# Optimization experiments

Measured on AMD Instinct MI355X. Metric: run time of the kernel, lower is better.

The kernel has to match this reference:

```python
import jax
import jax.numpy as jnp
from jax import lax

D_MODEL = 1024
BATCH = 2
SEQ = 8192
DEPTH = 2

GRID_W = 64
CTX_LEN = 256
EPS = 1e-6
D_FF = 4 * D_MODEL
N_MOD = 6

NA_HEADS = 8
NA_HEAD_DIM = D_MODEL // 16
NA_WIDTH = NA_HEADS * NA_HEAD_DIM
NA_KH = 8
NA_KW = 16

LRU_WIDTH = D_MODEL // 2
LRU_HEADS = 8
LRU_BLOCK = LRU_WIDTH // LRU_HEADS
LRU_CONV = 4
LRU_C = 8.0

GLA_HEADS = 4
GLA_DK = D_MODEL // 16
GLA_DV = D_MODEL // 8
GLA_KEY = GLA_HEADS * GLA_DK
GLA_VAL = GLA_HEADS * GLA_DV
GLA_RANK = 16
GLA_TAU = 16.0
GLA_CHUNK = 64

GQA_HEADS = 8
GQA_KV_HEADS = 2
GQA_HEAD_DIM = D_MODEL // 16
GQA_Q = GQA_HEADS * GQA_HEAD_DIM
GQA_KV = GQA_KV_HEADS * GQA_HEAD_DIM
Q_BLOCK = 128
ROPE_THETA = 10000.0

EVEN_IN = 3 * NA_WIDTH + 2 * LRU_WIDTH
EVEN_SPLITS = (NA_WIDTH, 2 * NA_WIDTH, 3 * NA_WIDTH, 3 * NA_WIDTH + LRU_WIDTH)
ODD_IN = 2 * GLA_KEY + 2 * GLA_VAL + 2 * GLA_RANK + GQA_Q + 2 * GQA_KV
ODD_SPLITS = (GLA_KEY, 2 * GLA_KEY, 2 * GLA_KEY + GLA_VAL, 2 * GLA_KEY + 2 * GLA_VAL,
              2 * GLA_KEY + 2 * GLA_VAL + 2 * GLA_RANK,
              2 * GLA_KEY + 2 * GLA_VAL + 2 * GLA_RANK + GQA_Q,
              2 * GLA_KEY + 2 * GLA_VAL + 2 * GLA_RANK + GQA_Q + GQA_KV)


F32 = jnp.float32


def rms_norm(x, w):
    xf = x.astype(F32)
    y = xf * lax.rsqrt(jnp.mean(xf * xf, axis=-1, keepdims=True) + EPS)
    return (y * w.astype(F32)).astype(x.dtype)


def modulate(x, shift, scale):
    return x * (1.0 + scale) + shift


def _split_heads(t, n_heads):
    return t.reshape(*t.shape[:-1], n_heads, t.shape[-1] // n_heads)


def _flip(t, direction):
    return t[:, ::-1] if direction else t


def squared_relu_mlp(u, w1, w2):
    return jnp.square(jax.nn.relu(u @ w1)) @ w2


def _rope_1d(x, pos):
    f = x.shape[-1] // 2
    inv = ROPE_THETA ** (-jnp.arange(f, dtype=F32) / f)
    ang = pos.astype(F32)[:, None] * inv[None, :]
    cos = jnp.cos(ang)[None, :, None, :]
    sin = jnp.sin(ang)[None, :, None, :]
    x1 = x[..., :f].astype(F32)
    x2 = x[..., f:].astype(F32)
    return jnp.concatenate([x1 * cos - x2 * sin, x2 * cos + x1 * sin], axis=-1)


def rope_2d(x, pos_row, pos_col):
    half = x.shape[-1] // 2
    return jnp.concatenate([_rope_1d(x[..., :half], pos_row),
                            _rope_1d(x[..., half:], pos_col)], axis=-1).astype(x.dtype)


def neighbourhood_attention(q_c, k_c, v_c, q_l, k_l, v_l, rpb, need_ctx):
    bsz, s, h, dh = q_l.shape
    rows = s // GRID_W
    kh = min(NA_KH, rows)
    scale = dh ** -0.5
    kg = k_l.reshape(bsz, rows, GRID_W, h, dh)
    vg = v_l.reshape(bsz, rows, GRID_W, h, dh)
    cols = jnp.arange(GRID_W)
    col_start = jnp.clip(cols - NA_KW // 2, 0, GRID_W - NA_KW)
    col_valid = (cols[None, :] >= col_start[:, None]) & (cols[None, :] < col_start[:, None] + NA_KW)
    d_col = jnp.clip(cols[None, :] - cols[:, None], 1 - NA_KW, NA_KW - 1) + (NA_KW - 1)

    def row_block(args):
        q_row, r = args
        start = jnp.clip(r - kh // 2, 0, rows - kh)
        k_rows = lax.dynamic_slice_in_dim(kg, start, kh, axis=1)
        v_rows = lax.dynamic_slice_in_dim(vg, start, kh, axis=1)
        d_row = start + jnp.arange(kh) - r + (NA_KH - 1)
        bias = rpb[:, d_row[None, :, None], d_col[:, None, :]]
        s_loc = jnp.einsum('bwhd,bkvhd->bhwkv', q_row, k_rows).astype(F32) * scale + bias.astype(F32)
        s_loc = jnp.where(col_valid[:, None, :], s_loc, -jnp.inf)
        s_ctx = jnp.einsum('bwhd,bchd->bhwc', q_row, k_c).astype(F32) * scale
        n_loc = kh * GRID_W
        p = jax.nn.softmax(jnp.concatenate([s_loc.reshape(bsz, h, GRID_W, n_loc), s_ctx], axis=-1), axis=-1)
        p = p.astype(v_l.dtype)
        p_loc = p[..., :n_loc].reshape(bsz, h, GRID_W, kh, GRID_W)
        return (jnp.einsum('bhwkv,bkvhd->bwhd', p_loc, v_rows)
                + jnp.einsum('bhwc,bchd->bwhd', p[..., n_loc:], v_c))

    q_rows = jnp.moveaxis(q_l.reshape(bsz, rows, GRID_W, h, dh), 1, 0)
    o = lax.map(row_block, (q_rows, jnp.arange(rows)))
    o_l = jnp.moveaxis(o, 0, 1).reshape(bsz, s, h * dh)
    o_c = None
    if need_ctx:
        sc = jnp.einsum('bqhd,bkhd->bhqk', q_c, k_c).astype(F32) * scale
        pc = jax.nn.softmax(sc, axis=-1).astype(v_c.dtype)
        o_c = jnp.einsum('bhqk,bkhd->bqhd', pc, v_c).reshape(bsz, q_c.shape[1], h * dh)
    return o_c, o_l


def depthwise_conv_centred(x, w, b):
    k, ch = w.shape
    y = lax.conv_general_dilated(x, w[:, None, :].astype(x.dtype), window_strides=(1,),
                                 padding=[(k // 2, k - 1 - k // 2)],
                                 dimension_numbers=('NWC', 'WIO', 'NWC'),
                                 feature_group_count=ch)
    return y + b


def rglru_gates(x, wa, ba, wx, bx, lam):
    bsz, t, ch = x.shape
    xb = x.reshape(bsz, t, LRU_HEADS, LRU_BLOCK)
    r = jax.nn.sigmoid((jnp.einsum('bthi,hij->bthj', xb, wa).reshape(bsz, t, ch) + ba).astype(F32))
    i = jax.nn.sigmoid((jnp.einsum('bthi,hij->bthj', xb, wx).reshape(bsz, t, ch) + bx).astype(F32))
    log_a = -LRU_C * r * jax.nn.softplus(-lam.astype(F32))
    a = jnp.exp(log_a)
    b = jnp.sqrt(-jnp.expm1(2.0 * log_a)) * (i * x.astype(F32))
    return a, b


def linear_recurrence(a, b, h0):
    b = b.at[:, 0].add(a[:, 0] * h0)

    def combine(left, right):
        a_l, b_l = left
        a_r, b_r = right
        return a_l * a_r, a_r * b_l + b_r

    _, h = lax.associative_scan(combine, (a, b), axis=1)
    return h


def rglru_mixer(x_c, g_c, x_l, g_l, conv_w, conv_b, wa, ba, wx, bx, lam, need_ctx):
    xc = depthwise_conv_centred(x_c, conv_w, conv_b)
    xl = depthwise_conv_centred(x_l, conv_w, conv_b)
    bsz = x_l.shape[0]
    ys_c, ys_l = [], []
    for d in range(2):
        a_c, b_c = rglru_gates(_flip(xc, d), wa[d], ba[d], wx[d], bx[d], lam[d])
        h_c = linear_recurrence(a_c, b_c, jnp.zeros((bsz, LRU_WIDTH), F32))
        a_l, b_l = rglru_gates(_flip(xl, d), wa[d], ba[d], wx[d], bx[d], lam[d])
        h_l = linear_recurrence(a_l, b_l, h_c[:, -1])
        ys_c.append(_flip(h_c, d))
        ys_l.append(_flip(h_l, d))
    out_l = (ys_l[0] + ys_l[1]).astype(x_l.dtype) * jax.nn.gelu(g_l)
    out_c = (ys_c[0] + ys_c[1]).astype(x_c.dtype) * jax.nn.gelu(g_c) if need_ctx else None
    return out_c, out_l


def even_mixer(u_c, u_l, w_in, rpb, conv_w, conv_b, wa, ba, wx, bx, lam, w_out, need_ctx):
    qc, kc, vc, xc, gc = jnp.split(u_c @ w_in, EVEN_SPLITS, axis=-1)
    ql, kl, vl, xl, gl = jnp.split(u_l @ w_in, EVEN_SPLITS, axis=-1)
    hs = lambda t: _split_heads(t, NA_HEADS)
    na_c, na_l = neighbourhood_attention(hs(qc), hs(kc), hs(vc), hs(ql), hs(kl), hs(vl), rpb, need_ctx)
    lru_c, lru_l = rglru_mixer(xc, gc, xl, gl, conv_w, conv_b, wa, ba, wx, bx, lam, need_ctx)
    y_l = jnp.concatenate([na_l, lru_l], axis=-1) @ w_out
    y_c = jnp.concatenate([na_c, lru_c], axis=-1) @ w_out if need_ctx else None
    return y_c, y_l


def gla_chunked(q, k, v, log_a, s0):
    bsz, t, h, dk = q.shape
    dv = v.shape[-1]
    n = t // GLA_CHUNK
    rs = lambda z: z.reshape(bsz, n, GLA_CHUNK, h, z.shape[-1]).transpose(1, 0, 3, 2, 4)
    q, k, v, g = rs(q), rs(k), rs(v), rs(log_a)
    b = jnp.cumsum(g, axis=3)
    b_last = b[..., -1:, :]
    q_in = q * jnp.exp(b)
    k_in = k * jnp.exp(-b)
    mask = jnp.tril(jnp.ones((GLA_CHUNK, GLA_CHUNK), dtype=bool))
    att = jnp.where(mask, jnp.einsum('nbhtd,nbhsd->nbhts', q_in, k_in), 0.0)
    o_intra = jnp.einsum('nbhts,nbhsv->nbhtv', att, v)
    u = jnp.einsum('nbhsd,nbhsv->nbhdv', k * jnp.exp(b_last - b), v)
    decay = jnp.exp(b_last[..., 0, :])

    def step(state, inp):
        dec, u_c = inp
        return dec[..., None] * state + u_c, state

    s_final, s_prev = lax.scan(step, s0, (decay, u))
    o = o_intra + jnp.einsum('nbhtd,nbhdv->nbhtv', q_in, s_prev)
    return o.transpose(1, 0, 3, 2, 4).reshape(bsz, t, h, dv), s_final


def gla_mixer(zc, zl, wa2, ba, norm_w, need_ctx):
    def prep(z, d):
        q, k, v, _, lr = z
        qf = _split_heads(q, GLA_HEADS).astype(F32) * (GLA_DK ** -0.5)
        kf = _split_heads(k, GLA_HEADS).astype(F32)
        vf = _split_heads(v, GLA_HEADS).astype(F32)
        lr_d = lr[..., d * GLA_RANK:(d + 1) * GLA_RANK]
        log_a = jax.nn.log_sigmoid((lr_d @ wa2[d] + ba[d]).astype(F32)) / GLA_TAU
        log_a = _split_heads(log_a, GLA_HEADS)
        return _flip(qf, d), _flip(kf, d), _flip(vf, d), _flip(log_a, d)

    bsz = zl[0].shape[0]
    outs_c, outs_l = [], []
    for d in range(2):
        s0 = jnp.zeros((bsz, GLA_HEADS, GLA_DK, GLA_DV), F32)
        o_c, s_ctx = gla_chunked(*prep(zc, d), s0)
        o_l, _ = gla_chunked(*prep(zl, d), s_ctx)
        outs_c.append(_flip(o_c, d))
        outs_l.append(_flip(o_l, d))

    def finish(o, gate):
        o = rms_norm(o.astype(gate.dtype), norm_w) * jax.nn.silu(_split_heads(gate, GLA_HEADS))
        return o.reshape(*o.shape[:-2], GLA_VAL)

    y_l = finish(outs_l[0] + outs_l[1], zl[3])
    y_c = finish(outs_c[0] + outs_c[1], zc[3]) if need_ctx else None
    return y_c, y_l


def gqa_mixer(zc, zl, q_norm_w, k_norm_w, pos_row, pos_col, need_ctx):
    group = GQA_HEADS // GQA_KV_HEADS
    scale = GQA_HEAD_DIM ** -0.5

    def heads(z):
        q, k, v = z
        q = rms_norm(_split_heads(q, GQA_HEADS), q_norm_w)
        k = rms_norm(_split_heads(k, GQA_KV_HEADS), k_norm_w)
        return q, k, _split_heads(v, GQA_KV_HEADS)

    qc, kc, vc = heads(zc)
    ql, kl, vl = heads(zl)
    ql = rope_2d(ql, pos_row, pos_col)
    kl = rope_2d(kl, pos_row, pos_col)
    bsz, s = ql.shape[:2]
    k_all = jnp.concatenate([kc, kl], axis=1)
    v_all = jnp.concatenate([vc, vl], axis=1)
# ... rest of the reference not shown
```

## Files before the change

### kernel.hip

```cpp
#include <hip/hip_runtime.h>
#include <hip/hip_cooperative_groups.h>
#include <hip/hip_fp16.h>
#include <cstdio>
#include <cstdint>
namespace cg = cooperative_groups;

#ifndef MEGA
#define MEGA 1
#endif
#ifndef REPMASK
#define REPMASK 0
#endif

typedef unsigned short bf16_t;
typedef short bf16x8 __attribute__((ext_vector_type(8)));
typedef short s16x4 __attribute__((ext_vector_type(4)));
typedef float f32x4 __attribute__((ext_vector_type(4)));
typedef float f32x16 __attribute__((ext_vector_type(16)));
typedef unsigned u32x4 __attribute__((ext_vector_type(4)));
typedef unsigned u32x2 __attribute__((ext_vector_type(2)));

constexpr int DM = 1024, NB = 2, SEQ = 8192, CTX = 256, PP = SEQ + CTX, NR = NB * PP;
constexpr float EPS = 1e-6f;
constexpr float LOG2E = 1.4426950408889634f;
// ... 9 lines not shown
constexpr size_t WS_WINE = WS_WFF2 + 2ull * 4096 * 1024 * 2;
constexpr size_t WS_WOUTE = WS_WINE + 2560ull * 1024 * 2;
constexpr size_t WS_WINO = WS_WOUTE + 1024ull * 1024 * 2;
constexpr size_t WS_WOUTO = WS_WINO + 2560ull * 1024 * 2;
constexpr size_t WS_WLRU = WS_WOUTO + 1024ull * 1024 * 2;
constexpr size_t WS_MOD = WS_WLRU + 2048ull * 64 * 2;
constexpr size_t WS_ROPE = WS_MOD + 2ull * 3 * 6144 * 4;
constexpr size_t WS_SP = WS_ROPE + 128ull * 16 * 8;
constexpr size_t WS_HC = WS_SP + 2ull * 512 * 4;
constexpr size_t WS_U = WS_HC + 512ull * 1024 * 4;
constexpr size_t WS_REG = WS_U + (size_t)NR * 1024 * 2;
constexpr size_t R0_Q = WS_REG;
constexpr size_t R0_K = R0_Q + (size_t)NR * 512 * 2;
constexpr size_t R0_VT = R0_K + (size_t)NR * 512 * 2;
constexpr size_t R0_XL = R0_VT + (size_t)NR * 512 * 2;
constexpr size_t R0_GG = R0_XL + (size_t)NR * 512 * 2;
constexpr size_t R0_XC = R0_GG + (size_t)NR * 512 * 2;
constexpr size_t R0_AB = R0_XC + (size_t)NR * 512 * 2;
constexpr size_t R0_SUM = R0_AB + 2ull * NR * 512 * 4;
constexpr size_t R0_END = R0_SUM + 2ull * 2 * 132 * 512 * 8;
constexpr size_t R_FF = WS_REG;
constexpr size_t RFF_END = R_FF + (size_t)NR * 4096 * 2;
constexpr size_t R1_GQ = WS_REG;
constexpr size_t R1_GK = R1_GQ + (size_t)NR * 256 * 2;
constexpr size_t R1_GV = R1_GK + (size_t)NR * 256 * 2;
constexpr size_t R1_GG = R1_GV + (size_t)NR * 512 * 2;
constexpr size_t R1_LR = R1_GG + (size_t)NR * 512 * 2;
constexpr size_t R1_QG = R1_LR + (size_t)NR * 32 * 4;
constexpr size_t R1_KG = R1_QG + (size_t)NR * 512 * 2;
constexpr size_t R1_VTG = R1_KG + (size_t)NR * 128 * 2;
constexpr size_t R1_UC = R1_VTG + (size_t)NR * 128 * 2;
constexpr size_t R1_DEC = R1_UC + 16ull * 132 * 8192 * 4;
constexpr size_t R1_END = R1_DEC + 16ull * 132 * 64 * 4;
constexpr size_t WS_BAR = 268435456ull - 16384ull;
constexpr size_t WS_NEED0 = (R0_END > RFF_END ? (R0_END > R1_END ? R0_END : R1_END) : (RFF_END > R1_END ? RFF_END : R1_END));
static_assert(WS_NEED0 <= WS_BAR, "workspace overlay runs into the barrier words");
constexpr size_t WS_NEED = 268435456ull;

struct Params {
    const float *x, *c, *ctx, *c_ctx, *norm1_w, *norm2_w, *w_mod, *b_mod, *w_ff1, *w_ff2;
    const float *w_in_even, *na_rpb, *lru_conv_w, *lru_conv_b, *lru_wa, *lru_ba, *lru_wx, *lru_bx, *lru_lambda, *w_out_even;
    const float *w_in_odd, *gla_wa2, *gla_ba, *gla_norm_w, *gqa_q_norm_w, *gqa_k_norm_w, *w_out_odd, *final_norm_w;
    float* out;
    unsigned char* ws;
    int ph_lo, ph_hi;
};

__device__ __forceinline__ unsigned f2bf(float f) { unsigned u = __float_as_uint(f); u += 0x7fffu + ((u >> 16) & 1u); return u >> 16; }
typedef float f32x2_t __attribute__((ext_vector_type(2)));
typedef __bf16 bf16x2_t __attribute__((ext_vector_type(2)));
__device__ __forceinline__ unsigned pack2(float a, float b) { const f32x2_t v = {a, b}; const bf16x2_t r = __builtin_convertvector(v, bf16x2_t); return __builtin_bit_cast(unsigned, r); }
__device__ __forceinline__ float bf2f(unsigned h) { return __uint_as_float(h << 16); }
__device__ __forceinline__ float bflo(unsigned w) { return __uint_as_float(w << 16); }
__device__ __forceinline__ float bfhi(unsigned w) { return __uint_as_float(w & 0xffff0000u); }
__device__ __forceinline__ float sigmoidf_(float z) { return __builtin_amdgcn_rcpf(1.f + __expf(-z)); }
__device__ __forceinline__ float wave_sum(float v) {
#pragma unroll
    for (int o = 32; o > 0; o >>= 1) v += __shfl_xor(v, o);
    return v;
}
__device__ __forceinline__ int clampi(int v, int lo, int hi) { return v < lo ? lo : (v > hi ? hi : v); }

__host__ __device__ __forceinline__ int phys2log(int P) { const int t = P >> 8, q = P & 255, bj = q >> 7, wc = (q >> 5) & 3, r = q & 31; return (t << 8) + 64 * wc + 32 * bj + r; }
__device__ __forceinline__ void tr_job(float* tile, const float* __restrict__ src, int Nsrc, bf16_t* __restrict__ dst, int K, int Ndst, int mode) {
    const int tid = VT;
    const int nkt = K >> 6, ntiles = (Ndst >> 6) * nkt;
    for (int t = VB; t < ntiles; t += NVB) {
        const int n0 = (t / nkt) << 6, k0 = (t % nkt) << 6;
// ... 27 lines not shown
            const float* w = p.w_mod + (size_t)l * 1024 * 6144 + n0 + col;
            float a0 = 0.f, a1 = 0.f, a2 = 0.f;
#pragma unroll 8
            for (int k = kg * 256; k < kg * 256 + 256; ++k) { const float wv = w[(size_t)k * 6144]; a0 += sv[k] * wv; a1 += sv[1024 + k] * wv; a2 += sv[2048 + k] * wv; }
            red[(kg * 3 + 0) * 64 + col] = a0; red[(kg * 3 + 1) * 64 + col] = a1; red[(kg * 3 + 2) * 64 + col] = a2;
            __syncthreads();
            if (tid < 192) { const int j = tid >> 6, cc = tid & 63;
                const float s = red[(0 * 3 + j) * 64 + cc] + red[(1 * 3 + j) * 64 + cc] + red[(2 * 3 + j) * 64 + cc] + red[(3 * 3 + j) * 64 + cc];
                MOD[(l * 3 + j) * 6144 + n0 + cc] = s + p.b_mod[l * 6144 + n0 + cc]; }
            __syncthreads();
        }
    }
    {
        const int gt = bid * 256 + tid, gn = nblk * 256;
        float2* rope = (float2*)(ws + WS_ROPE);
        for (int i = gt; i < 2048; i += gn) { const int pos = i >> 4, f = i & 15; const float inv = powf(10000.f, -(float)f / 16.f); const float ang = (float)pos * inv; float s, c; sincosf(ang, &s, &c); rope[i] = make_float2(c, s); }
        float* spt = (float*)(ws + WS_SP);
        for (int i = gt; i < 1024; i += gn) spt[i] = log1pf(__expf(-p.lru_lambda[i]));
        bf16_t* wl = (bf16_t*)(ws + WS_WLRU);
        for (int i = gt; i < 2048 * 64; i += gn) { const int n = i >> 6, k = i & 63; const int h = n >> 8, d = (n >> 7) & 1, j = (n & 127) >> 1, g = n & 1;
            const float* W = g ? p.lru_wx : p.lru_wa; wl[i] = (bf16_t)f2bf(W[(((size_t)(d * 8 + h) * 64 + k) * 64) + j]); }
    }
    float* tile = (float*)smem;
    for (int l = 0; l < 2; ++l) {
        tr_job(tile, p.w_ff1 + (size_t)l * 1024 * 4096, 4096, (bf16_t*)(ws + WS_WFF1) + (size_t)l * 4096 * 1024, 1024, 4096, 0);
        tr_job(tile, p.w_ff2 + (size_t)l * 4096 * 1024, 1024, (bf16_t*)(ws + WS_WFF2) + (size_t)l * 4096 * 1024, 4096, 1024, 0);
    }
    tr_job(tile, p.w_in_even, 2560, (bf16_t*)(ws + WS_WINE), 1024, 2560, 0);
    tr_job(tile, p.w_out_even, 1024, (bf16_t*)(ws + WS_WOUTE), 1024, 1024, 0);
    tr_job(tile, p.w_in_odd, 2336, (bf16_t*)(ws + WS_WINO), 1024, 2560, 1);
    tr_job(tile, p.w_out_odd, 1024, (bf16_t*)(ws + WS_WOUTO), 1024, 1024, 0);
}

__device__ __forceinline__ void phase_ln(const float* __restrict__ srcL, const float* __restrict__ srcC, const float* __restrict__ nw, const float* __restrict__ mod, int sh_slot, int sc_slot, bool latent_only, bf16_t* __restrict__ U) {
    const int lane = VT & 63, gw = VB * 4 + (VT >> 6), nwt = NVB * 4;
    const int nrows = latent_only ? NB * SEQ : NR;
    for (int idx = gw; idx < nrows; idx += nwt) {
        int b, pi; if (latent_only) { b = idx >> 13; pi = 256 + (idx & 8191); } else { b = idx / PP; pi = idx - b * PP; }
        const int R = b * PP + pi; const bool isc = pi < 256; const int ms = isc ? 2 : b;
        const float* src = isc ? srcC + (size_t)(b * 256 + pi) * 1024 : srcL + (size_t)(b * 8192 + pi - 256) * 1024;
        f32x4 v[4]; float ss = 0.f;
#pragma unroll
        for (int i = 0; i < 4; ++i) { v[i] = *(const f32x4*)(src + i * 256 + lane * 4); ss += v[i][0] * v[i][0] + v[i][1] * v[i][1] + v[i][2] * v[i][2] + v[i][3] * v[i][3]; }
        ss = wave_sum(ss);
        const float rstd = rsqrtf(ss * (1.f / 1024.f) + EPS);
        const float* sh = mod + ms * 6144 + sh_slot * 1024; const float* sc = mod + ms * 6144 + sc_slot * 1024;
#pragma unroll
        for (int i = 0; i < 4; ++i) { const int n = i * 256 + lane * 4;
            const f32x4 w4 = *(const f32x4*)(nw + n), s4 = *(const f32x4*)(sc + n), h4 = *(const f32x4*)(sh + n);
            const f32x4 y = v[i] * rstd * w4 * (s4 + 1.f) + h4;
            *(u32x2*)(U + (size_t)R * 1024 + n) = (u32x2){pack2(y[0], y[1]), pack2(y[2], y[3])}; }
    }
}

__device__ __forceinline__ void phase_final(const float* __restrict__ fw, float* __restrict__ out) {
    const int lane = VT & 63, gw = VB * 4 + (VT >> 6), nwt = NVB * 4;
    for (int idx = gw; idx < NB * SEQ; idx += nwt) {
        float* row = out + (size_t)idx * 1024;
        f32x4 v[4]; float ss = 0.f;
#pragma unroll
        for (int i = 0; i < 4; ++i) { v[i] = *(const f32x4*)(row + i * 256 + lane * 4); ss += v[i][0] * v[i][0] + v[i][1] * v[i][1] + v[i][2] * v[i][2] + v[i][3] * v[i][3]; }
        ss = wave_sum(ss);
        const float rstd = rsqrtf(ss * (1.f / 1024.f) + EPS);
#pragma unroll
        for (int i = 0; i < 4; ++i) { const int n = i * 256 + lane * 4; const f32x4 w4 = *(const f32x4*)(fw + n); *(f32x4*)(row + n) = v[i] * rstd * w4; }
    }
}

template <class Epi>
__device__ __forceinline__ void gemm128_phase(char* smem, const bf16_t* __restrict__ A, int lda, const bf16_t* __restrict__ WT, int K, int nMt, int nNt, int rowmode, int lru, const Epi& epi) {
    bf16_t* As = (bf16_t*)smem; bf16_t* Bs = As + 128 * 72;
    const int tid = VT, lane = tid & 63, wid = tid >> 6, wm = wid >> 1, wn = wid & 1;
    const int lr = lane & 15, lq = lane >> 4;
    const int ntiles = nMt * nNt;
    for (int tile = VB; tile < ntiles; tile += NVB) {
        const int mt = tile / nNt, nt = tile - mt * nNt;
        const int row0 = rowmode ? ((mt >> 6) * PP + 256 + (mt & 63) * 128) : mt * 128;
        const bf16_t* Ag = A + (size_t)row0 * lda + (lru ? (nt >> 1) * 64 : 0);
        const bf16_t* Bg = WT + (size_t)nt * 128 * K;
        f32x4 acc[4][4];
#pragma unroll
        for (int i = 0; i < 4; ++i)
#pragma unroll
            for (int j = 0; j < 4; ++j) acc[i][j] = (f32x4){0.f, 0.f, 0.f, 0.f};
        u32x4 ra[4], rb[4];
#pragma unroll
        for (int i = 0; i < 4; ++i) { const int c = tid + 256 * i, r = c >> 3, kc = (c & 7) * 8; ra[i] = *(const u32x4*)(Ag + (size_t)r * lda + kc); rb[i] = *(const u32x4*)(Bg + (size_t)r * K + kc); }
        for (int k0 = 0; k0 < K; k0 += 64) {
            __syncthreads();
#pragma unroll
            for (int i = 0; i < 4; ++i) { const int c = tid + 256 * i, r = c >> 3, kc = (c & 7) * 8; *(u32x4*)(As + r * 72 + kc) = ra[i]; *(u32x4*)(Bs + r * 72 + kc) = rb[i]; }
            __syncthreads();
            if (k0 + 64 < K) {
#pragma unroll
                for (int i = 0; i < 4; ++i) { const int c = tid + 256 * i, r = c >> 3, kc = (c & 7) * 8 + k0 + 64; ra[i] = *(const u32x4*)(Ag + (size_t)r * lda + kc); rb[i] = *(const u32x4*)(Bg + (size_t)r * K + kc); }
            }
#pragma unroll
            for (int ks = 0; ks < 2; ++ks) {
                bf16x8 af[4], bfr[4];
#pragma unroll
                for (int i = 0; i < 4; ++i) { af[i] = *(const bf16x8*)(As + (wm * 64 + i * 16 + lr) * 72 + ks * 32 + lq * 8); bfr[i] = *(const bf16x8*)(Bs + (wn * 64 + i * 16 + lr) * 72 + ks * 32 + lq * 8); }
#pragma unroll
                for (int mi = 0; mi < 4; ++mi)
#pragma unroll
                    for (int ni = 0; ni < 4; ++ni) acc[mi][ni] = __builtin_amdgcn_mfma_f32_16x16x32_bf16(bfr[ni], af[mi], acc[mi][ni], 0, 0, 0);
// ... 110 lines not shown
                if (isq) {
#pragma unroll
                    for (int ni = 0; ni < 4; ++ni) { const f32x4 v = y[ni] * (0.125f * LOG2E); *(u32x2*)(Qg + (size_t)R * 512 + (nb - 1536) + ni * 16 + lq * 4) = (u32x2){pack2(v[0], v[1]), pack2(v[2], v[3])}; }
                } else {
#pragma unroll
                    for (int ni = 0; ni < 4; ++ni) { const f32x4 v = y[ni]; *(u32x2*)(Kg + (size_t)R * 128 + (nb - 2048) + ni * 16 + lq * 4) = (u32x2){pack2(v[0], v[1]), pack2(v[2], v[3])}; }
                } }
        } else if (nb < 2304) {
            const int kvh = (nb - 2176) >> 6;
#pragma unroll
            for (int mi = 0; mi < 4; ++mi) { const int R = Rb + mi * 16 + lr; const int b = R / PP, pi = R - b * PP;
#pragma unroll
                for (int ni = 0; ni < 4; ++ni) { bf16_t* vp = VTg + ((size_t)((b * 2 + kvh) * 64 + ni * 16 + lq * 4)) * PP + pi;
#pragma unroll
                    for (int e = 0; e < 4; ++e) vp[(size_t)e * PP] = (bf16_t)f2bf(acc[mi][ni][e]); } }
        } else if (nb == 2304) {
#pragma unroll
            for (int mi = 0; mi < 4; ++mi) { const int R = Rb + mi * 16 + lr;
#pragma unroll
                for (int ni = 0; ni < 2; ++ni) *(f32x4*)(LR + (size_t)R * 32 + ni * 16 + lq * 4) = acc[mi][ni]; }
        }
    }
};

#define ATT_THR 8.0f
__device__ __forceinline__ unsigned cvt_pk_bf16(float lo, float hi) { return pack2(lo, hi); }
__device__ __forceinline__ float vmax3(float a, float b, float c) { float r; asm("v_max3_f32 %0, %1, %2, %3" : "=v"(r) : "v"(a), "v"(b), "v"(c)); return r; }
__device__ __forceinline__ float vadd(float a, float b) { return a + b; }
__device__ __forceinline__ void attn_unit(char* smem, const bf16_t* __restrict__ Qp, int ldq, const bf16_t* __restrict__ Kp, int ldk, const bf16_t* __restrict__ VTp,
                                          bf16_t* __restrict__ Op, int ldo, int ntiles, int mode, int r0, int rs0, const float* __restrict__ rpb_h) {
    bf16_t* Ks = (bf16_t*)smem;
    bf16_t* Vs = Ks + 2 * 64 * 72;
    float* rp = (float*)(Vs + 2 * 64 * 72);
    const int tid = threadIdx.x, lane = tid & 63, w = tid >> 6, l31 = lane & 31, lh = lane >> 5;
    if (mode == 1) { for (int i = tid; i < 465; i += 512) rp[i] = rpb_h[i] * LOG2E; }
    bf16x8 qf[4];
    { const bf16_t* q = Qp + (size_t)(w * 32 + l31) * ldq + lh * 8;
#pragma unroll
        for (int ks = 0; ks < 4; ++ks) qf[ks] = *(const bf16x8*)(q + ks * 16); }
    f32x16 ot[2], negm;
#pragma unroll
    for (int i = 0; i < 16; ++i) { ot[0][i] = 0.f; ot[1][i] = 0.f; negm[i] = 0.f; }
    float l = 0.f;
    u32x4 rk, rv;
    const int sr = tid >> 3, scc = (tid & 7) * 8;
#define ATT_GLOAD(t_) do { const int t__ = (t_); const int pos__ = (mode == 1) ? (t__ < 4 ? t__ * 64 : 256 + (rs0 + t__ - 4) * 64) : t__ * 64; \
        rk = *(const u32x4*)(Kp + (size_t)(pos__ + sr) * ldk + scc); rv = *(const u32x4*)(VTp + (size_t)sr * PP + pos__ + scc); } while (0)
#define ATT_SSTORE(buf_) do { *(u32x4*)(Ks + (buf_) * 64 * 72 + sr * 72 + scc) = rk; *(u32x4*)(Vs + (buf_) * 64 * 72 + sr * 72 + scc) = rv; } while (0)
    ATT_GLOAD(0); ATT_SSTORE(0); __syncthreads();
    for (int t = 0; t < ntiles; ++t) {
        if (t + 1 < ntiles) ATT_GLOAD(t + 1);
        const bf16_t* ks_ = Ks + (t & 1) * 64 * 72; const bf16_t* vs_ = Vs + (t & 1) * 64 * 72;
        bool skip = false; int kr = 0, rq = 0;
        const bool local = (mode == 1) && (t >= 4);
        if (local) { kr = rs0 + t - 4; rq = r0 + (w >> 1); const int rsq = clampi(rq - 4, 0, 120); skip = (kr < rsq) || (kr >= rsq + 8); }
        if (!skip) {
            f32x16 st[2];
#pragma unroll
            for (int kt = 0; kt < 2; ++kt) {
                const bf16x8 kf0 = *(const bf16x8*)(ks_ + (kt * 32 + l31) * 72 + lh * 8);
                st[kt] = __builtin_amdgcn_mfma_f32_32x32x16_bf16(kf0, qf[0], negm, 0, 0, 0);
#pragma unroll
                for (int ks = 1; ks < 4; ++ks) { const bf16x8 kf = *(const bf16x8*)(ks_ + (kt * 32 + l31) * 72 + ks * 16 + lh * 8); st[kt] = __builtin_amdgcn_mfma_f32_32x32x16_bf16(kf, qf[ks], st[kt], 0, 0, 0); }
            }
            asm volatile("s_nop 11" : "+v"(st[0]), "+v"(st[1]));
            if (local) { const int qc = (w & 1) * 32 + l31, cs = clampi(qc - 8, 0, 48); const float* rrow = rp + (kr - rq + 7) * 31;
#pragma unroll
// ... 306 lines not shown
        const unsigned gen = old / nloc;
        if (old + 1u == (gen + 1u) * nloc) {
            __builtin_amdgcn_fence(__ATOMIC_RELEASE, "agent");
            asm volatile("s_waitcnt vmcnt(0)" ::: "memory");
            const unsigned og = xb_add(&bar[XB_TOP], 1u);
            const unsigned tg = og / nx;
            if (og + 1u == (tg + 1u) * nx) xb_add(&bar[XB_TOPGEN], 1u);
            else XB_SPIN(xb_ld(&bar[XB_TOPGEN]) == tg, bar);
            __builtin_amdgcn_fence(__ATOMIC_ACQUIRE, "agent");
            xb_add(&bar[XB_XGEN(b.x)], 1u);
            asm volatile("s_waitcnt vmcnt(0)" ::: "memory");
        } else {
            XB_SPIN(xb_ld(&bar[XB_XGEN(b.x)]) == gen, bar);
            __builtin_amdgcn_fence(__ATOMIC_ACQUIRE, "agent");
            asm volatile("s_waitcnt vmcnt(0)" ::: "memory");
        }
    }
    __syncthreads();
}


namespace pg8 {
#define PG8_LAS __attribute__((address_space(3)))
typedef unsigned short bf16_t;
typedef short bf16x8 __attribute__((ext_vector_type(8)));
typedef float f32x4 __attribute__((ext_vector_type(4)));
typedef unsigned u32x4 __attribute__((ext_vector_type(4)));
constexpr int BM = 256, BK = 64, HALF = 128, HTB = HALF * BK * 2  , STAGE_BYTES = 8 * HTB, NXCD = 8, WGM = 8;

__host__ __device__ __forceinline__ int lds_byte(int r, int c) { const int st = (r >> 4) * 2 + (c >> 5), rr = r & 15, cc = c & 31, ob = rr * 64 + cc * 2; return st * 1024 + (ob ^ (((ob >> 9) & 1) << 5)); }
__host__ __device__ __forceinline__ void stage_rc(int b, int& R, int& C) { const int st = b / 1024, sb = b % 1024, swz = sb ^ (((sb >> 9) & 1) << 5); R = (st >> 1) * 16 + swz / 64; C = (st & 1) * 32 + (swz % 64) / 2; }
__host__ __device__ __forceinline__ int perm32(int rho) { const int n = rho >> 4, i = rho & 15; return 8 * (i >> 2) + 4 * n + (i & 3); }

struct Unit { int pm, pn; };
struct Gemm { const bf16_t* A; const bf16_t* Bt; int M, N, K; };

struct StaticOrder {
    int nM, nN, nwg, G, c;
    __host__ __device__ void init(int M, int N, int G_, int c_) { nM = M / BM; nN = N / BM; nwg = nM * nN; G = G_; c = c_; }
    __host__ __device__ bool next(int i, Unit& u) const {
        const long L = (long)i * G + c; if (L >= nwg) return false;
        int wgid = (int)L; { const int q = nwg / NXCD, r = nwg % NXCD, xcd = wgid % NXCD, off = wgid / NXCD; wgid = (xcd < r ? xcd * (q + 1) : r * (q + 1) + (xcd - r) * q) + off; }
        const int nig = WGM * nN, gid = wgid / nig, fm = gid * WGM, gsz = (nM - fm) < WGM ? (nM - fm) : WGM;
        u.pm = fm + ((wgid % nig) % gsz); u.pn = (wgid % nig) / gsz; return true;
    }
    __device__ __forceinline__ void a_ready(const Unit&) const {}
    __device__ __forceinline__ void done(const Unit&) const {}
};
template <class Epi, class Sched, bool ALIGN_EPI = false, bool SP2 = false>
__device__ __forceinline__ void gemm_phase(PG8_LAS unsigned char* lds, const Gemm g, const Sched& S, const Epi& E) {
    const int tid = threadIdx.x, wid = __builtin_amdgcn_readfirstlane(tid >> 6), lane = tid & 63, wr = wid >> 2, wc = wid & 3, fr = lane & 15, fq = lane >> 4;
    const int K = g.K, nt = K / BK;
    unsigned voffA[2], voffB[2];
#pragma unroll
    for (int i = 0; i < 2; ++i) { int R, C; stage_rc(tid * 16 + i * 8192, R, C); const int Rb = Epi::PERM ? ((R & ~31) + perm32(R & 31)) : R;
        voffA[i] = (unsigned)(R * K + C) * 2u; voffB[i] = (unsigned)(Rb * K + C) * 2u; }
    const size_t kstep = (size_t)(BK * 2);
    const size_t hstep = (size_t)HALF * K * 2;
    const size_t tstep = 2 * hstep;
    const unsigned ldsw = (unsigned)wid * 1024u;
    const int aoff = lds_byte(wr * 64 + fr, fq * 8), boff = lds_byte(wc * 32 + fr, fq * 8);
#define PG8_SA(b, h) (((b) * 2 + (h)) * HTB)
#define PG8_SB(b, h) ((4 + (b) * 2 + (h)) * HTB)
#define PG8_STAGE(bufoff, gbase, voff) do { _Pragma("unroll") for (int _i = 0; _i < 2; ++_i) \
        __builtin_amdgcn_global_load_lds((const unsigned*)((const char*)(gbase) + (voff)[_i]), (PG8_LAS unsigned*)(lds + (bufoff) + ldsw + _i * 8192), 16, 0, 0); } while (0)
#define PG8_LDA(dst, b, h) do { _Pragma("unroll") for (int m = 0; m < 4; ++m) _Pragma("unroll") for (int k = 0; k < 2; ++k) dst[m][k] = *(const PG8_LAS bf16x8*)(lds + PG8_SA(b, h) + aoff + m * 2048 + k * 1024); } while (0)
#define PG8_LDB(dst, b, h) do { _Pragma("unroll") for (int n = 0; n < 2; ++n) _Pragma("unroll") for (int k = 0; k < 2; ++k) dst[n][k] = *(const PG8_LAS bf16x8*)(lds + PG8_SB(b, h) + boff + n * 2048 + k * 1024); } while (0)
#define PG8_MMA(ai, bj, At, Bt) do { __builtin_amdgcn_s_setprio(1); _Pragma("unroll") for (int m = 0; m < 4; ++m) _Pragma("unroll") for (int n = 0; n < 2; ++n) _Pragma("unroll") for (int k = 0; k < 2; ++k) \
        acc[ai][bj][m][n] = __builtin_amdgcn_mfma_f32_16x16x32_bf16(Bt[n][k], At[m][k], acc[ai][bj][m][n], 0, 0, 0); __builtin_amdgcn_s_setprio(0); } while (0)
#define PG8_WAIT_V(n) asm volatile("s_waitcnt vmcnt(" #n ")" ::: "memory")
#define PG8_WAIT_L(n) asm volatile("s_waitcnt lgkmcnt(" #n ")" ::: "memory")
#define PG8_BAR __builtin_amdgcn_s_barrier()
#define PG8_SCHED __builtin_amdgcn_sched_barrier(0)
    Unit cur, nxt; int ui = 0;
    if (!S.next(0, cur)) return;
    f32x4 acc[2][2][4][2];
#pragma unroll
    for (int a = 0; a < 2; ++a)
#pragma unroll
        for (int b = 0; b < 2; ++b)
#pragma unroll
            for (int m = 0; m < 4; ++m)
#pragma unroll
                for (int n = 0; n < 2; ++n) acc[a][b][m][n] = (f32x4){0.f, 0.f, 0.f, 0.f};
    bf16x8 At[4][2], B0[2][2], B1[2][2];
    const char* cA = (const char*)g.A + (size_t)cur.pm * tstep; const char* cB = (const char*)g.Bt + (size_t)cur.pn * tstep;
    S.a_ready(cur);
    if constexpr (SP2) {
        PG8_STAGE(PG8_SB(0, 0), cB, voffB); PG8_STAGE(PG8_SB(0, 1), cB + hstep, voffB); PG8_STAGE(PG8_SA(0, 0), cA, voffA); PG8_STAGE(PG8_SA(0, 1), cA + hstep, voffA);
        if (wr == 1) PG8_BAR;
        PG8_WAIT_V(2); PG8_BAR;
        PG8_STAGE(PG8_SB(1, 0), cB + kstep, voffB); PG8_STAGE(PG8_SA(1, 0), cA + kstep, voffA); PG8_STAGE(PG8_SB(1, 1), cB + hstep + kstep, voffB);
        PG8_WAIT_V(6); PG8_BAR;
    } else {
        PG8_STAGE(PG8_SB(0, 0), cB, voffB); PG8_STAGE(PG8_SA(0, 0), cA, voffA); PG8_STAGE(PG8_SB(0, 1), cB + hstep, voffB); PG8_STAGE(PG8_SA(0, 1), cA + hstep, voffA);
        if (wr == 1) PG8_BAR;
        PG8_WAIT_V(4); PG8_BAR;
        PG8_STAGE(PG8_SB(1, 0), cB + kstep, voffB); PG8_STAGE(PG8_SA(1, 0), cA + kstep, voffA); PG8_STAGE(PG8_SB(1, 1), cB + hstep + kstep, voffB);
        PG8_WAIT_V(6); PG8_BAR;
    }
    for (;;) {
        const bool has_next = S.next(ui + 1, nxt);
        const char* nA = has_next ? (const char*)g.A + (size_t)nxt.pm * tstep : cA; const char* nB = has_next ? (const char*)g.Bt + (size_t)nxt.pn * tstep : cB;
        for (int t = 0; t < nt; t += 2) {
            const bool last = (t == nt - 2);
            const char* a1 = cA + (size_t)(t + 1) * kstep;
            const char* a2 = last ? nA : cA + (size_t)(t + 2) * kstep; const char* b2 = last ? nB : cB + (size_t)(t + 2) * kstep;
            const char* a3 = a2 + kstep; const char* b3 = b2 + kstep;
            if (last && has_next) S.a_ready(nxt);
            if constexpr (SP2) {
            PG8_LDB(B0, 0, 0); PG8_LDB(B1, 0, 1); PG8_SCHED; PG8_LDA(At, 0, 0); PG8_STAGE(PG8_SA(1, 1), a1 + hstep, voffA);
            PG8_WAIT_V(8); PG8_WAIT_L(0); PG8_BAR; PG8_MMA(0, 0, At, B0); PG8_MMA(0, 1, At, B1); PG8_BAR; PG8_SCHED;
            PG8_LDA(At, 0, 1); PG8_STAGE(PG8_SB(0, 0), b2, voffB); PG8_STAGE(PG8_SB(0, 1), b2 + hstep, voffB); PG8_STAGE(PG8_SA(0, 0), a2, voffA);
            PG8_WAIT_V(8); PG8_WAIT_L(0); PG8_BAR; PG8_MMA(1, 0, At, B0); PG8_MMA(1, 1, At, B1); PG8_BAR; PG8_SCHED;
            PG8_LDB(B0, 1, 0); PG8_LDB(B1, 1, 1); PG8_SCHED; PG8_LDA(At, 1, 0); PG8_STAGE(PG8_SA(0, 1), a2 + hstep, voffA);
            PG8_WAIT_V(8); PG8_WAIT_L(0); PG8_BAR; PG8_MMA(0, 0, At, B0); PG8_MMA(0, 1, At, B1); PG8_BAR; PG8_SCHED;
            PG8_LDA(At, 1, 1); PG8_STAGE(PG8_SB(1, 0), b3, voffB); PG8_STAGE(PG8_SB(1, 1), b3 + hstep, voffB); PG8_STAGE(PG8_SA(1, 0), a3, voffA);
            PG8_WAIT_V(8); PG8_WAIT_L(0); PG8_BAR; PG8_MMA(1, 0, At, B0); PG8_MMA(1, 1, At, B1); PG8_BAR; PG8_SCHED;
            } else {
            PG8_LDB(B0, 0, 0); PG8_SCHED; PG8_LDA(At, 0, 0); PG8_STAGE(PG8_SA(1, 1), a1 + hstep, voffA);
            PG8_WAIT_L(8); PG8_BAR; PG8_WAIT_L(0); PG8_MMA(0, 0, At, B0); PG8_BAR; PG8_SCHED;
            PG8_LDB(B1, 0, 1); PG8_STAGE(PG8_SB(0, 0), b2, voffB);
            PG8_BAR; PG8_WAIT_L(0); PG8_MMA(0, 1, At, B1); PG8_BAR;
            PG8_LDA(At, 0, 1); PG8_STAGE(PG8_SA(0, 0), a2, voffA);
            PG8_BAR; PG8_WAIT_L(0); PG8_MMA(1, 0, At, B0); PG8_BAR; PG8_SCHED;
            PG8_STAGE(PG8_SB(0, 1), b2 + hstep, voffB);
            PG8_WAIT_V(6); PG8_BAR; PG8_MMA(1, 1, At, B1); PG8_BAR;
            PG8_LDB(B0, 1, 0); PG8_SCHED; PG8_LDA(At, 1, 0); PG8_STAGE(PG8_SA(0, 1), a2 + hstep, voffA);
            PG8_WAIT_L(8); PG8_BAR; PG8_WAIT_L(0); PG8_MMA(0, 0, At, B0); PG8_BAR; PG8_SCHED;
            PG8_LDB(B1, 1, 1); PG8_STAGE(PG8_SB(1, 0), b3, voffB);
            PG8_BAR; PG8_WAIT_L(0); PG8_MMA(0, 1, At, B1); PG8_BAR;
            PG8_LDA(At, 1, 1); PG8_STAGE(PG8_SA(1, 0), a3, voffA);
            PG8_BAR; PG8_WAIT_L(0); PG8_MMA(1, 0, At, B0); PG8_BAR; PG8_SCHED;
            PG8_STAGE(PG8_SB(1, 1), b3 + hstep, voffB);
            PG8_WAIT_V(6); PG8_BAR; PG8_MMA(1, 1, At, B1); PG8_BAR;
            }
// ... 26 lines not shown
#undef PG8_WAIT_L
#undef PG8_BAR
#undef PG8_SCHED
}
}

template <class E> struct EpiAdapt {
    static constexpr bool PERM = false, AFTER_DRAIN = false;
    E e;
    __device__ __forceinline__ void operator()(const f32x4 (&acc)[2][2][4][2], const pg8::Unit& u, int wr, int wc, int fr, int fq) const {
        const int lane = fq * 16 + fr;
#pragma unroll
        for (int ai = 0; ai < 2; ++ai) {
            f32x4 a2[4][4];
#pragma unroll
            for (int m = 0; m < 4; ++m)
#pragma unroll
                for (int bj = 0; bj < 2; ++bj)
#pragma unroll
                    for (int n = 0; n < 2; ++n) a2[m][bj * 2 + n] = acc[ai][bj][m][n];
            e(a2, u.pm * 256 + ai * 128 + wr * 64, u.pn * 256 + wc * 64, lane);
        }
    }
};
struct LatentOrder {
    pg8::StaticOrder S;
    __device__ void init(int N, int G, int c) { S.init(64 * 256, N, G, c); }
    __device__ bool next(int i, pg8::Unit& u) const { if (!S.next(i, u)) return false; u.pm = u.pm + 1 + (u.pm >= 32 ? 1 : 0); return true; }
    __device__ __forceinline__ void a_ready(const pg8::Unit&) const {}
    __device__ __forceinline__ void done(const pg8::Unit&) const {}
};
template <class E> __device__ __forceinline__ void gemm256(char* smem_all, const bf16_t* A, const bf16_t* WT, int N, int K, bool latent_only, const E& e) {
    PG8_LAS unsigned char* lds = (PG8_LAS unsigned char*)smem_all;
    pg8::Gemm g{A, WT, NR, N, K};
    EpiAdapt<E> ea{e};
    if (latent_only) { LatentOrder S; S.init(N, (int)gridDim.x, (int)blockIdx.x); pg8::gemm_phase<EpiAdapt<E>, LatentOrder, true, true>(lds, g, S, ea); }
    else { pg8::StaticOrder S; S.init(NR, N, (int)gridDim.x, (int)blockIdx.x); pg8::gemm_phase<EpiAdapt<E>, pg8::StaticOrder, true, true>(lds, g, S, ea); }
}

template <int ph> __device__ __forceinline__ void run_phase(const Params& p, char* smem_all) {
    char* smem = smem_all + (threadIdx.x >> 8) * HALF_LDS;
    unsigned char* ws = p.ws;
    float* MOD = (float*)(ws + WS_MOD); float* Hc = (float*)(ws + WS_HC); float* Hl = p.out; bf16_t* U = (bf16_t*)(ws + WS_U);
    if constexpr (ph == 0) { phase_prologue(p, smem); }
    if constexpr (ph == 1) { phase_ln(p.x, p.ctx, p.norm1_w, MOD, 0, 1, false, U); }
    if constexpr (ph == 2) { { EpiInEven e{(bf16_t*)(ws + R0_Q), (bf16_t*)(ws + R0_K), (bf16_t*)(ws + R0_VT), (bf16_t*)(ws + R0_XL), (bf16_t*)(ws + R0_GG)};
        gemm256(smem_all, U, (const bf16_t*)(ws + WS_WINE), 2560, 1024, false, e); } }
    if constexpr (ph == 3) { phase_na(p, smem_all); }
    if constexpr (ph == 4) { { EpiLru e{(const bf16_t*)(ws + R0_XC), (__half2*)(ws + R0_AB), p.lru_ba, p.lru_bx, (const float*)(ws + WS_SP)};
        gemm128_phase(smem, (const bf16_t*)(ws + R0_XC), 512, (const bf16_t*)(ws + WS_WLRU), 64, 132, 16, 0, 1, e); } }
    if constexpr (ph == 5) { phase_scan1(p); }
    if constexpr (ph == 6) { phase_scan2(p); }
    if constexpr (ph == 7) { { EpiResid e{p.x, p.ctx, Hl, Hc, MOD, 2}; gemm256(smem_all, U, (const bf16_t*)(ws + WS_WOUTE), 1024, 1024, false, e); } }
    if constexpr (ph == 8) { phase_ln(Hl, Hc, p.norm2_w, MOD, 3, 4, false, U); }
    if constexpr (ph == 9) { { EpiFF1 e{(bf16_t*)(ws + R_FF)}; gemm256(smem_all, U, (const bf16_t*)(ws + WS_WFF1), 4096, 1024, false, e); } }
    if constexpr (ph == 10) { { EpiResid e{Hl, Hc, Hl, Hc, MOD, 5}; gemm256(smem_all, (const bf16_t*)(ws + R_FF), (const bf16_t*)(ws + WS_WFF2), 1024, 4096, false, e); } }
    if constexpr (ph == 11) { phase_ln(Hl, Hc, p.norm1_w + 1024, MOD + 3 * 6144, 0, 1, false, U); }
    if constexpr (ph == 12) { { EpiInOdd e{(bf16_t*)(ws + R1_GQ), (bf16_t*)(ws + R1_GK), (bf16_t*)(ws + R1_GV), (bf16_t*)(ws + R1_GG), (bf16_t*)(ws + R1_QG), (bf16_t*)(ws + R1_KG), (bf16_t*)(ws + R1_VTG),
                          (float*)(ws + R1_LR), p.gqa_q_norm_w, p.gqa_k_norm_w, (const float2*)(ws + WS_ROPE)};
        gemm256(smem_all, U, (const bf16_t*)(ws + WS_WINO), 2560, 1024, false, e); } }
    if constexpr (ph == 13) { phase_gla1(p, smem); }
    if constexpr (ph == 14) { phase_gla2(p); phase_gqa(p, smem_all); if constexpr ((REPMASK >> 21) & 1) phase_gqa(p, smem_all); }
    if constexpr (ph == 15) { phase_gla3(p, smem); }
    if constexpr (ph == 16) { { EpiResid e{Hl, Hc, Hl, Hc, MOD + 3 * 6144, 2}; gemm256(smem_all, U, (const bf16_t*)(ws + WS_WOUTO), 1024, 1024, true, e); } }
    if constexpr (ph == 17) { phase_ln(Hl, Hc, p.norm2_w + 1024, MOD + 3 * 6144, 3, 4, true, U); }
    if constexpr (ph == 18) { { EpiFF1 e{(bf16_t*)(ws + R_FF)}; gemm256(smem_all, U, (const bf16_t*)(ws + WS_WFF1) + (size_t)4096 * 1024, 4096, 1024, true, e); } }
    if constexpr (ph == 19) { { EpiResid e{Hl, Hc, Hl, Hc, MOD + 3 * 6144, 5}; gemm256(smem_all, (const bf16_t*)(ws + R_FF), (const bf16_t*)(ws + WS_WFF2) + (size_t)4096 * 1024, 1024, 4096, true, e); } }
    if constexpr (ph == 20) { phase_final(p.final_norm_w, Hl); }
}

#if MEGA
template <int PH> __device__ __forceinline__ void run_all(const Params& p, char* smem, cg::grid_group& grid, const XcdBarrier& xb) {
    if constexpr (PH < NPHASE) {
        run_phase<PH>(p, smem);
        if constexpr ((REPMASK >> PH) & 1) { xcd_barrier(xb); run_phase<PH>(p, smem); }
        if constexpr (PH + 1 < NPHASE) { if constexpr (PH == 0) grid.sync(); else xcd_barrier(xb); }
        run_all<PH + 1>(p, smem, grid, xb);
    }
}
__global__ void __launch_bounds__(512, 2) hybrid_fwd(Params p) {
    extern __shared__ __attribute__((aligned(16))) char smem[];
    __shared__ uint4 xb_words;
    cg::grid_group grid = cg::this_grid();
    if (threadIdx.x == 0) xb_words = make_uint4(0u, 0u, 0u, 0u);
    __syncthreads();
    const XcdBarrier xb = xcd_barrier_post((unsigned*)(p.ws + WS_BAR), (volatile LAS unsigned*)&xb_words);
    run_all<0>(p, smem, grid, xb);
}
#else
template <int PH> __global__ void __launch_bounds__(512, 2) phase_k(Params p) {
// ... 44 lines not shown
```

Measured before the change: 1.987 ms.

## Split-K the context-row GEMMs for w_out and FF2, folding partial sums into next LN

```diff
diff --git a/kernel.hip b/kernel.hip
--- a/kernel.hip
+++ b/kernel.hip
@@ -65,8 +65,12 @@
 constexpr size_t R1_UC = R1_VTG + (size_t)NR * 128 * 2;
 constexpr size_t R1_DEC = R1_UC + 16ull * 132 * 8192 * 4;
 constexpr size_t R1_END = R1_DEC + 16ull * 132 * 64 * 4;
+constexpr size_t WS_P1 = R0_Q;
+constexpr size_t WS_P2 = RFF_END;
+constexpr size_t WS_P2_END = WS_P2 + 16ull * 512 * 1024 * 4;
 constexpr size_t WS_BAR = 268435456ull - 16384ull;
 constexpr size_t WS_NEED0 = (R0_END > RFF_END ? (R0_END > R1_END ? R0_END : R1_END) : (RFF_END > R1_END ? RFF_END : R1_END));
+static_assert(WS_P2_END <= WS_BAR, "ff2 partials run into the barrier words");
 static_assert(WS_NEED0 <= WS_BAR, "workspace overlay runs into the barrier words");
 constexpr size_t WS_NEED = 268435456ull;
 
@@ -160,7 +164,8 @@
     tr_job(tile, p.w_out_odd, 1024, (bf16_t*)(ws + WS_WOUTO), 1024, 1024, 0);
 }
 
-__device__ __forceinline__ void phase_ln(const float* __restrict__ srcL, const float* __restrict__ srcC, const float* __restrict__ nw, const float* __restrict__ mod, int sh_slot, int sc_slot, bool latent_only, bf16_t* __restrict__ U) {
+__device__ __forceinline__ void phase_ln(const float* __restrict__ srcL, const float* __restrict__ srcC, const float* __restrict__ nw, const float* __restrict__ mod, int sh_slot, int sc_slot, bool latent_only, bf16_t* __restrict__ U,
+                                         const float* __restrict__ cP = nullptr, int nsplit = 0, const float* __restrict__ cG = nullptr, float* __restrict__ cW = nullptr) {
     const int lane = VT & 63, gw = VB * 4 + (VT >> 6), nwt = NVB * 4;
     const int nrows = latent_only ? NB * SEQ : NR;
     for (int idx = gw; idx < nrows; idx += nwt) {
@@ -169,7 +174,15 @@
         const float* src = isc ? srcC + (size_t)(b * 256 + pi) * 1024 : srcL + (size_t)(b * 8192 + pi - 256) * 1024;
         f32x4 v[4]; float ss = 0.f;
 #pragma unroll
-        for (int i = 0; i < 4; ++i) { v[i] = *(const f32x4*)(src + i * 256 + lane * 4); ss += v[i][0] * v[i][0] + v[i][1] * v[i][1] + v[i][2] * v[i][2] + v[i][3] * v[i][3]; }
+        for (int i = 0; i < 4; ++i) v[i] = *(const f32x4*)(src + i * 256 + lane * 4);
+        if (isc && cP) { const float* g = cG; const int cr = b * 256 + pi;
+#pragma unroll
+            for (int i = 0; i < 4; ++i) { f32x4 a = (f32x4){0.f, 0.f, 0.f, 0.f};
+                for (int s = 0; s < nsplit; ++s) a += *(const f32x4*)(cP + ((size_t)s * 512 + cr) * 1024 + i * 256 + lane * 4);
+                v[i] += *(const f32x4*)(g + i * 256 + lane * 4) * a;
+                if (cW) *(f32x4*)(cW + (size_t)cr * 1024 + i * 256 + lane * 4) = v[i]; } }
+#pragma unroll
+        for (int i = 0; i < 4; ++i) ss += v[i][0] * v[i][0] + v[i][1] * v[i][1] + v[i][2] * v[i][2] + v[i][3] * v[i][3];
         ss = wave_sum(ss);
         const float rstd = rsqrtf(ss * (1.f / 1024.f) + EPS);
         const float* sh = mod + ms * 6144 + sh_slot * 1024; const float* sc = mod + ms * 6144 + sc_slot * 1024;
@@ -198,7 +211,8 @@
 template <class Epi>
 __device__ __forceinline__ void gemm128_phase(char* smem, const bf16_t* __restrict__ A, int lda, const bf16_t* __restrict__ WT, int K, int nMt, int nNt, int rowmode, int lru, const Epi& epi) {
     bf16_t* As = (bf16_t*)smem; bf16_t* Bs = As + 128 * 72;
-    const int tid = VT, lane = tid & 63, wid = tid >> 6, wm = wid >> 1, wn = wid & 1;
+    int tid_ = VT; asm volatile("" : "+v"(tid_));
+    const int tid = tid_, lane = tid & 63, wid = tid >> 6, wm = wid >> 1, wn = wid & 1;
     const int lr = lane & 15, lq = lane >> 4;
     const int ntiles = nMt * nNt;
     for (int tile = VB; tile < ntiles; tile += NVB) {
@@ -375,7 +389,8 @@
     bf16_t* Ks = (bf16_t*)smem;
     bf16_t* Vs = Ks + 2 * 64 * 72;
     float* rp = (float*)(Vs + 2 * 64 * 72);
-    const int tid = threadIdx.x, lane = tid & 63, w = tid >> 6, l31 = lane & 31, lh = lane >> 5;
+    int tid_ = threadIdx.x; asm volatile("" : "+v"(tid_));
+    const int tid = tid_, lane = tid & 63, w = tid >> 6, l31 = lane & 31, lh = lane >> 5;
     if (mode == 1) { for (int i = tid; i < 465; i += 512) rp[i] = rpb_h[i] * LOG2E; }
     bf16x8 qf[4];
     { const bf16_t* q = Qp + (size_t)(w * 32 + l31) * ldq + lh * 8;
@@ -748,8 +763,8 @@
 __host__ __device__ __forceinline__ void stage_rc(int b, int& R, int& C) { const int st = b / 1024, sb = b % 1024, swz = sb ^ (((sb >> 9) & 1) << 5); R = (st >> 1) * 16 + swz / 64; C = (st & 1) * 32 + (swz % 64) / 2; }
 __host__ __device__ __forceinline__ int perm32(int rho) { const int n = rho >> 4, i = rho & 15; return 8 * (i >> 2) + 4 * n + (i & 3); }
 
-struct Unit { int pm, pn; };
-struct Gemm { const bf16_t* A; const bf16_t* Bt; int M, N, K; };
+struct Unit { int pm, pn, ks; };
+struct Gemm { const bf16_t* A; const bf16_t* Bt; int M, N, K, Kloop; };
 
 struct StaticOrder {
     int nM, nN, nwg, G, c;
@@ -758,15 +773,16 @@
         const long L = (long)i * G + c; if (L >= nwg) return false;
         int wgid = (int)L; { const int q = nwg / NXCD, r = nwg % NXCD, xcd = wgid % NXCD, off = wgid / NXCD; wgid = (xcd < r ? xcd * (q + 1) : r * (q + 1) + (xcd - r) * q) + off; }
         const int nig = WGM * nN, gid = wgid / nig, fm = gid * WGM, gsz = (nM - fm) < WGM ? (nM - fm) : WGM;
-        u.pm = fm + ((wgid % nig) % gsz); u.pn = (wgid % nig) / gsz; return true;
+        u.pm = fm + ((wgid % nig) % gsz); u.pn = (wgid % nig) / gsz; u.ks = 0; return true;
     }
     __device__ __forceinline__ void a_ready(const Unit&) const {}
     __device__ __forceinline__ void done(const Unit&) const {}
 };
 template <class Epi, class Sched, bool ALIGN_EPI = false, bool SP2 = false>
 __device__ __forceinline__ void gemm_phase(PG8_LAS unsigned char* lds, const Gemm g, const Sched& S, const Epi& E) {
-    const int tid = threadIdx.x, wid = __builtin_amdgcn_readfirstlane(tid >> 6), lane = tid & 63, wr = wid >> 2, wc = wid & 3, fr = lane & 15, fq = lane >> 4;
-    const int K = g.K, nt = K / BK;
+    int tid_ = threadIdx.x; asm volatile("" : "+v"(tid_));
+    const int tid = tid_, wid = __builtin_amdgcn_readfirstlane(tid >> 6), lane = tid & 63, wr = wid >> 2, wc = wid & 3, fr = lane & 15, fq = lane >> 4;
+    const int K = g.K, nt = g.Kloop / BK; const size_t kslice = (size_t)g.Kloop * 2;
     unsigned voffA[2], voffB[2];
 #pragma unroll
     for (int i = 0; i < 2; ++i) { int R, C; stage_rc(tid * 16 + i * 8192, R, C); const int Rb = Epi::PERM ? ((R & ~31) + perm32(R & 31)) : R;
@@ -800,7 +816,7 @@
 #pragma unroll
                 for (int n = 0; n < 2; ++n) acc[a][b][m][n] = (f32x4){0.f, 0.f, 0.f, 0.f};
     bf16x8 At[4][2], B0[2][2], B1[2][2];
-    const char* cA = (const char*)g.A + (size_t)cur.pm * tstep; const char* cB = (const char*)g.Bt + (size_t)cur.pn * tstep;
+    const char* cA = (const char*)g.A + (size_t)cur.pm * tstep + (size_t)cur.ks * kslice; const char* cB = (const char*)g.Bt + (size_t)cur.pn * tstep + (size_t)cur.ks * kslice;
     S.a_ready(cur);
     if constexpr (SP2) {
         PG8_STAGE(PG8_SB(0, 0), cB, voffB); PG8_STAGE(PG8_SB(0, 1), cB + hstep, voffB); PG8_STAGE(PG8_SA(0, 0), cA, voffA); PG8_STAGE(PG8_SA(0, 1), cA + hstep, voffA);
@@ -817,7 +833,7 @@
     }
     for (;;) {
         const bool has_next = S.next(ui + 1, nxt);
-        const char* nA = has_next ? (const char*)g.A + (size_t)nxt.pm * tstep : cA; const char* nB = has_next ? (const char*)g.Bt + (size_t)nxt.pn * tstep : cB;
+        const char* nA = has_next ? (const char*)g.A + (size_t)nxt.pm * tstep + (size_t)nxt.ks * kslice : cA; const char* nB = has_next ? (const char*)g.Bt + (size_t)nxt.pn * tstep + (size_t)nxt.ks * kslice : cB;
         for (int t = 0; t < nt; t += 2) {
             const bool last = (t == nt - 2);
             const char* a1 = cA + (size_t)(t + 1) * kstep;
@@ -910,10 +926,39 @@
 };
 template <class E> __device__ __forceinline__ void gemm256(char* smem_all, const bf16_t* A, const bf16_t* WT, int N, int K, bool latent_only, const E& e) {
     PG8_LAS unsigned char* lds = (PG8_LAS unsigned char*)smem_all;
-    pg8::Gemm g{A, WT, NR, N, K};
+    pg8::Gemm g{A, WT, NR, N, K, K};
     EpiAdapt<E> ea{e};
     if (latent_only) { LatentOrder S; S.init(N, (int)gridDim.x, (int)blockIdx.x); pg8::gemm_phase<EpiAdapt<E>, LatentOrder, true, true>(lds, g, S, ea); }
     else { pg8::StaticOrder S; S.init(NR, N, (int)gridDim.x, (int)blockIdx.x); pg8::gemm_phase<EpiAdapt<E>, pg8::StaticOrder, true, true>(lds, g, S, ea); }
+}
+struct CtxSplitOrder {
+    int nN, nsplit, total, G, c;
+    __device__ void init(int N, int nsplit_, int G_, int c_) { nN = N / 256; nsplit = nsplit_; total = 2 * nN * nsplit; G = G_; c = c_; }
+    __device__ bool next(int i, pg8::Unit& u) const { const int L = i * G + c; if (L >= total) return false; u.ks = L % nsplit; const int q = L / nsplit; u.pn = q % nN; u.pm = (q / nN) ? 33 : 0; return true; }
+    __device__ __forceinline__ void a_ready(const pg8::Unit&) const {}
+    __device__ __forceinline__ void done(const pg8::Unit&) const {}
+};
+struct EpiPartial {
+    static constexpr bool PERM = false, AFTER_DRAIN = false;
+    float* P; int N;
+    __device__ __forceinline__ void operator()(const f32x4 (&acc)[2][2][4][2], const pg8::Unit& u, int wr, int wc, int fr, int fq) const {
+        float* base = P + ((size_t)u.ks * 512 + (u.pm ? 256 : 0)) * N + u.pn * 256 + wc * 64;
+#pragma unroll
+        for (int ai = 0; ai < 2; ++ai)
+#pragma unroll
+            for (int m = 0; m < 4; ++m) { float* rowp = base + (size_t)(ai * 128 + wr * 64 + m * 16 + fr) * N;
+#pragma unroll
+                for (int bj = 0; bj < 2; ++bj)
+#pragma unroll
+                    for (int n = 0; n < 2; ++n) *(f32x4*)(rowp + (bj * 2 + n) * 16 + fq * 4) = acc[ai][bj][m][n]; }
+    }
+};
+__device__ __forceinline__ void gemm256_ctx_splitk(char* smem_all, const bf16_t* A, const bf16_t* WT, int N, int K, int nsplit, float* P) {
+    PG8_LAS unsigned char* lds = (PG8_LAS unsigned char*)smem_all;
+    pg8::Gemm g{A, WT, NR, N, K, K / nsplit};
+    EpiPartial ep{P, N};
+    CtxSplitOrder S; S.init(N, nsplit, (int)gridDim.x, (int)blockIdx.x);
+    pg8::gemm_phase<EpiPartial, CtxSplitOrder, true, true>(lds, g, S, ep);
 }
 
 template <int ph> __device__ __forceinline__ void run_phase(const Params& p, char* smem_all) {
@@ -929,11 +974,13 @@
         gemm128_phase(smem, (const bf16_t*)(ws + R0_XC), 512, (const bf16_t*)(ws + WS_WLRU), 64, 132, 16, 0, 1, e); } }
     if constexpr (ph == 5) { phase_scan1(p); }
     if constexpr (ph == 6) { phase_scan2(p); }
-    if constexpr (ph == 7) { { EpiResid e{p.x, p.ctx, Hl, Hc, MOD, 2}; gemm256(smem_all, U, (const bf16_t*)(ws + WS_WOUTE), 1024, 1024, false, e); } }
-    if constexpr (ph == 8) { phase_ln(Hl, Hc, p.norm2_w, MOD, 3, 4, false, U); }
+    if constexpr (ph == 7) { { EpiResid e{p.x, p.ctx, Hl, Hc, MOD, 2}; gemm256(smem_all, U, (const bf16_t*)(ws + WS_WOUTE), 1024, 1024, true, e);
+        gemm256_ctx_splitk(smem_all, U, (const bf16_t*)(ws + WS_WOUTE), 1024, 1024, 4, (float*)(ws + WS_P1)); } }
+    if constexpr (ph == 8) { phase_ln(Hl, p.ctx, p.norm2_w, MOD, 3, 4, false, U, (const float*)(ws + WS_P1), 4, MOD + 2 * 6144 + 2 * 1024, Hc); }
     if constexpr (ph == 9) { { EpiFF1 e{(bf16_t*)(ws + R_FF)}; gemm256(smem_all, U, (const bf16_t*)(ws + WS_WFF1), 4096, 1024, false, e); } }
-    if constexpr (ph == 10) { { EpiResid e{Hl, Hc, Hl, Hc, MOD, 5}; gemm256(smem_all, (const bf16_t*)(ws + R_FF), (const bf16_t*)(ws + WS_WFF2), 1024, 4096, false, e); } }
-    if constexpr (ph == 11) { phase_ln(Hl, Hc, p.norm1_w + 1024, MOD + 3 * 6144, 0, 1, false, U); }
+    if constexpr (ph == 10) { { EpiResid e{Hl, Hc, Hl, Hc, MOD, 5}; gemm256(smem_all, (const bf16_t*)(ws + R_FF), (const bf16_t*)(ws + WS_WFF2), 1024, 4096, true, e);
+        gemm256_ctx_splitk(smem_all, (const bf16_t*)(ws + R_FF), (const bf16_t*)(ws + WS_WFF2), 1024, 4096, 16, (float*)(ws + WS_P2)); } }
+    if constexpr (ph == 11) { phase_ln(Hl, Hc, p.norm1_w + 1024, MOD + 3 * 6144, 0, 1, false, U, (const float*)(ws + WS_P2), 16, MOD + 2 * 6144 + 5 * 1024, nullptr); }
     if constexpr (ph == 12) { { EpiInOdd e{(bf16_t*)(ws + R1_GQ), (bf16_t*)(ws + R1_GK), (bf16_t*)(ws + R1_GV), (bf16_t*)(ws + R1_GG), (bf16_t*)(ws + R1_QG), (bf16_t*)(ws + R1_KG), (bf16_t*)(ws + R1_VTG),
                           (float*)(ws + R1_LR), p.gqa_q_norm_w, p.gqa_k_norm_w, (const float2*)(ws + WS_ROPE)};
         gemm256(smem_all, U, (const bf16_t*)(ws + WS_WINO), 2560, 1024, false, e); } }
```

Measured after the change: 1.924 ms. -3.2%, faster.
